# Optimization experiments

Hardware: AMD Instinct MI355X
Metric: run time of the kernel (lower is better)

Reference implementation:

```python
import math
import jax, jax.numpy as jnp
from jax import lax
import numpy as np

D_MODEL = 4096
BATCH = 2
SEQ = 4096
DEPTH = 1

MIX_WIDTH = D_MODEL
ML_HEADS = 8
ML_DV = MIX_WIDTH // 2 // ML_HEADS
ML_DQK = ML_DV // 2
ML_WIDTH = ML_HEADS * ML_DV
ML_QK_WIDTH = ML_HEADS * ML_DQK
ML_CHUNK = 64
ML_CONV = 4
NSA_HEADS = 16
NSA_HD = (MIX_WIDTH - ML_WIDTH) // NSA_HEADS
NSA_GROUPS = 4
NSA_HPG = NSA_HEADS // NSA_GROUPS
NSA_WIDTH = NSA_HEADS * NSA_HD
NSA_KV_WIDTH = NSA_GROUPS * NSA_HD
CMP_STRIDE = 16
CMP_LEN = 2 * CMP_STRIDE
CMP_HIDDEN = 2 * NSA_HD
SEL_LEN = 64
SEL_TOPK = 16
SEL_QBLOCK = 64
WIN = 512
WIN_QBLOCK = 128
N_BRANCH = 3
REL_BUCKETS = 32
REL_MAX_DIST = 128
PLE_DIM = 256
EPS = 1e-6
NEG_INF = -1e30
FORCE_SCORE = 1e4
IN_SPLITS = (ML_QK_WIDTH, ML_QK_WIDTH, ML_WIDTH, ML_WIDTH, ML_WIDTH, ML_HEADS, ML_HEADS,
             NSA_WIDTH, NSA_KV_WIDTH, NSA_KV_WIDTH, NSA_KV_WIDTH, NSA_KV_WIDTH,
             NSA_KV_WIDTH, NSA_KV_WIDTH, NSA_HEADS * N_BRANCH, NSA_WIDTH)
IN_WIDTH = sum(IN_SPLITS)


def _split(u, widths):
    offs = np.cumsum(widths)[:-1].tolist()
    return jnp.split(u, offs, axis=-1)


def _rmsnorm(x, w):
    xf = x.astype(jnp.float32)
    y = xf * lax.rsqrt(jnp.mean(xf * xf, axis=-1, keepdims=True) + EPS)
    return (y * w.astype(jnp.float32)).astype(x.dtype)


def _causal_conv(x, w):
    K, S = w.shape[0], x.shape[1]
    xp = jnp.pad(x, ((0, 0), (K - 1, 0), (0, 0)))
    return sum(xp[:, j:j + S] * w[j] for j in range(K))


def _rel_bucket(dist):
    n = jnp.maximum(dist, 0)
    max_exact = REL_BUCKETS // 2
    nf = jnp.maximum(n, 1).astype(jnp.float32)
    large = max_exact + (jnp.log(nf / max_exact) / math.log(REL_MAX_DIST / max_exact)
                         * (REL_BUCKETS - max_exact)).astype(jnp.int32)
    large = jnp.minimum(large, REL_BUCKETS - 1)
    return jnp.where(n < max_exact, n, large)


def _masked_softmax(scores, mask):
    s = jnp.where(mask, scores, NEG_INF)
    return jnp.where(mask, jax.nn.softmax(s, axis=-1), 0.0)


def _mlstm(q, k, v, log_i, log_f):
    B, S, NH, _ = q.shape
    nc = S // ML_CHUNK

    def to_chunks(a):
        a = a.astype(jnp.float32).reshape((B, nc, ML_CHUNK) + a.shape[2:])
        return jnp.swapaxes(jnp.moveaxis(a, 1, 0), 2, 3)

    tril = jnp.tril(jnp.ones((ML_CHUNK, ML_CHUNK), dtype=bool))

    def step(carry, xs):
        C, n, m = carry
        qc, kc, vc, li, lf = xs
        b = jnp.cumsum(lf, axis=-1)
        D = jnp.where(tril, b[..., :, None] - b[..., None, :] + li[..., None, :], -jnp.inf)
        a = b + m[..., None]
        m_t = jnp.maximum(a, jnp.max(D, axis=-1))
        Dw = jnp.exp(D - m_t[..., None])
        inter = jnp.exp(a - m_t)
        sc = jnp.einsum('bhtd,bhsd->bhts', qc, kc) * Dw
        num = inter[..., None] * jnp.einsum('bhtd,bhdv->bhtv', qc, C) + jnp.einsum('bhts,bhsv->bhtv', sc, vc)
        den = inter * jnp.einsum('bhtd,bhd->bht', qc, n) + jnp.sum(sc, axis=-1)
        h = num / jnp.maximum(jnp.abs(den), jnp.exp(-m_t))[..., None]
        bL = b[..., -1]
        w = bL[..., None] - b + li
        m_new = jnp.maximum(bL + m, jnp.max(w, axis=-1))
        wk = jnp.exp(w - m_new[..., None])
        decay = jnp.exp(bL + m - m_new)
        C_new = decay[..., None, None] * C + jnp.einsum('bhs,bhsd,bhsv->bhdv', wk, kc, vc)
        n_new = decay[..., None] * n + jnp.einsum('bhs,bhsd->bhd', wk, kc)
        return (C_new, n_new, m_new), h

    init = (jnp.zeros((B, NH, ML_DQK, ML_DV), jnp.float32),
            jnp.zeros((B, NH, ML_DQK), jnp.float32),
            jnp.zeros((B, NH), jnp.float32))
    _, h = lax.scan(step, init, (to_chunks(q), to_chunks(k), to_chunks(v),
                                 to_chunks(log_i), to_chunks(log_f)))
    h = jnp.moveaxis(jnp.swapaxes(h, 2, 3), 0, 1)
    return h.reshape(B, S, NH, ML_DV)


def _compress(x, pe, w1, w2):
    B, S, G, hd = x.shape
    seg = x.reshape(B, S // CMP_STRIDE, CMP_STRIDE, G, hd)
    blk = jnp.concatenate([seg[:, :-1], seg[:, 1:]], axis=2) + pe[:, None, :]
    blk = jnp.moveaxis(blk, 2, 3).reshape(B, -1, G, CMP_LEN * hd)
    return jax.nn.silu(blk @ w1) @ w2


def _nsa(q, kc, vc, ks, vs, kwin, vwin, g, q_norm_w, k_norm_w,
         pe_k, pe_v, k_w1, k_w2, v_w1, v_w2, rel_bias):
    B, S = q.shape[:2]
    G, Hg, hd = NSA_GROUPS, NSA_HPG, NSA_HD
    scale = hd ** -0.5
    t = jnp.arange(S)
    qg = _rmsnorm(q.reshape(B, S, G, Hg, hd), q_norm_w)

    kcmp = _rmsnorm(_compress(kc.reshape(B, S, G, hd), pe_k, k_w1, k_w2), k_norm_w[0])
    vcmp = _compress(vc.reshape(B, S, G, hd), pe_v, v_w1, v_w2)
    n_cmp = S // CMP_STRIDE - 1
    cmp_start = jnp.arange(n_cmp) * CMP_STRIDE
    dist_c = t[:, None] - (cmp_start + CMP_LEN - 1)[None, :]
    bias_c = rel_bias[_rel_bucket(dist_c)].reshape(S, n_cmp, G, Hg).transpose(2, 3, 0, 1)
    sc = jnp.einsum('bsghd,bcgd->bghsc', qg, kcmp).astype(jnp.float32) * scale + bias_c.astype(jnp.float32)
    p_c = _masked_softmax(sc, dist_c >= 0)
    o_c = jnp.einsum('bghsc,bcgd->bsghd', p_c.astype(vcmp.dtype), vcmp)

    n_sel = S // SEL_LEN
    sel_start = jnp.arange(n_sel) * SEL_LEN
    overlap = ((cmp_start[:, None] < sel_start[None, :] + SEL_LEN)
               & (cmp_start[:, None] + CMP_LEN > sel_start[None, :])).astype(jnp.float32)
    imp = jnp.einsum('bghsc,cn->bgsn', p_c, overlap)
    cur = (t // SEL_LEN)[:, None]
    blk_i = jnp.arange(n_sel)[None, :]
    forced = (blk_i == 0) | (blk_i == cur) | (blk_i == cur - 1)
    imp = jnp.where(forced, FORCE_SCORE, imp)
    imp = jnp.where(blk_i > cur, NEG_INF, imp)
    k_top = min(SEL_TOPK, n_sel)
    _, idx = lax.top_k(imp, k_top)

    ks_b = _rmsnorm(ks.reshape(B, n_sel, SEL_LEN, G, hd), k_norm_w[1]).transpose(0, 3, 1, 2, 4)
    vs_b = vs.reshape(B, n_sel, SEL_LEN, G, hd).transpose(0, 3, 1, 2, 4)
    nqb = S // SEL_QBLOCK
    q_blocks = jnp.moveaxis(qg.reshape(B, nqb, SEL_QBLOCK, G, Hg, hd), 1, 0)
    idx_blocks = idx.reshape(B, G, nqb, SEL_QBLOCK, k_top).transpose(2, 0, 1, 3, 4)
    t_blocks = t.reshape(nqb, SEL_QBLOCK)
    tbl = rel_bias.reshape(REL_BUCKETS, G, Hg).transpose(1, 0, 2)
    bi = jnp.arange(B)[:, None, None, None]
    gi = jnp.arange(G)[None, :, None, None]
    n_keys = k_top * SEL_LEN

    def sel_block(args):
        qb, ib, tb = args
        kg = ks_b[bi, gi, ib].reshape(B, G, SEL_QBLOCK, n_keys, hd)
        vg = vs_b[bi, gi, ib].reshape(B, G, SEL_QBLOCK, n_keys, hd)
        pos = (ib[..., None] * SEL_LEN + jnp.arange(SEL_LEN)).reshape(B, G, SEL_QBLOCK, n_keys)
        dist = tb[:, None] - pos
        bias = jnp.moveaxis(tbl[gi, _rel_bucket(dist)], -1, 2)
        s = jnp.einsum('bqghd,bgqkd->bghqk', qb, kg).astype(jnp.float32) * scale + bias.astype(jnp.float32)
        pr = _masked_softmax(s, (dist >= 0)[:, :, None])
        return jnp.einsum('bghqk,bgqkd->bqghd', pr.astype(vg.dtype), vg)

    o_s = lax.map(sel_block, (q_blocks, idx_blocks, t_blocks))
    o_s = jnp.moveaxis(o_s, 0, 1).reshape(B, S, G, Hg, hd)

    nwb = S // WIN_QBLOCK
    n_back = WIN // WIN_QBLOCK

    def band(a):
        ap = jnp.pad(a, ((0, 0), (WIN, 0), (0, 0), (0, 0))).reshape(B, nwb + n_back, WIN_QBLOCK, G, hd)
        return jnp.concatenate([ap[:, j:j + nwb] for j in range(n_back + 1)], axis=2)

    kwb = band(_rmsnorm(kwin.reshape(B, S, G, hd), k_norm_w[2]))
    vwb = band(vwin.reshape(B, S, G, hd))
    qw = qg.reshape(B, nwb, WIN_QBLOCK, G, Hg, hd)
    kw_len = (n_back + 1) * WIN_QBLOCK
    qi = jnp.arange(WIN_QBLOCK)
    ki = jnp.arange(kw_len)
    dist_w = qi[:, None] + WIN - ki[None, :]
    k_abs = jnp.arange(nwb)[:, None, None] * WIN_QBLOCK - WIN + ki[None, None, :]
    mask_w = (dist_w >= 0) & (dist_w < WIN) & (k_abs >= 0)
    bias_w = rel_bias[_rel_bucket(dist_w)].reshape(WIN_QBLOCK, kw_len, G, Hg).transpose(2, 3, 0, 1)
    s = jnp.einsum('bnqghd,bnkgd->bnghqk', qw, kwb).astype(jnp.float32) * scale + bias_w.astype(jnp.float32)
    pr = _masked_softmax(s, mask_w[None, :, None, None])
    o_w = jnp.einsum('bnghqk,bnkgd->bnqghd', pr.astype(vwb.dtype), vwb).reshape(B, S, G, Hg, hd)

    gs = jax.nn.sigmoid(g.reshape(B, S, G, Hg, N_BRANCH))
    o = gs[..., 0:1] * o_c + gs[..., 1:2] * o_s + gs[..., 2:3] * o_w
    return o.reshape(B, S, NSA_WIDTH)


def setup_inputs(seed: int = 0) -> dict:
    key = jax.random.key(seed)
    ks = jax.random.split(key, 20)
    L = DEPTH

    def nrm(k, shape, s):
        return s * jax.random.normal(k, shape, jnp.float32)

    return {
        'x': nrm(ks[0], (BATCH, SEQ, D_MODEL), 1.0),
        'p': nrm(ks[1], (DEPTH, BATCH, SEQ, PLE_DIM), 1.0),
        'norm_w': 1.0 + nrm(ks[2], (L, D_MODEL), 0.05),
        'w_in': nrm(ks[3], (L, D_MODEL, IN_WIDTH), D_MODEL ** -0.5),
        'ml_conv_w': nrm(ks[4], (L, ML_CONV, 2 * ML_QK_WIDTH), ML_CONV ** -0.5),
        'ml_i_bias': nrm(ks[5], (L, ML_HEADS), 0.1),
        'ml_f_bias': 3.0 + nrm(ks[6], (L, ML_HEADS), 0.5),
        'ml_head_norm_w': 1.0 + nrm(ks[7], (L, ML_HEADS, ML_DV), 0.05),
        'nsa_q_norm_w': 1.0 + nrm(ks[8], (L, NSA_HD), 0.05),
        'nsa_k_norm_w': 1.0 + nrm(ks[9], (L, N_BRANCH, NSA_HD), 0.05),
        'cmp_pe_k': nrm(ks[10], (L, CMP_LEN, NSA_HD), 0.1),
        'cmp_pe_v': nrm(ks[11], (L, CMP_LEN, NSA_HD), 0.1),
        'cmp_k_w1': nrm(ks[12], (L, CMP_LEN * NSA_HD, CMP_HIDDEN), (CMP_LEN * NSA_HD) ** -0.5),
        'cmp_k_w2': nrm(ks[13], (L, CMP_HIDDEN, NSA_HD), CMP_HIDDEN ** -0.5),
        'cmp_v_w1': nrm(ks[14], (L, CMP_LEN * NSA_HD, CMP_HIDDEN), (CMP_LEN * NSA_HD) ** -0.5),
        'cmp_v_w2': nrm(ks[15], (L, CMP_HIDDEN, NSA_HD), CMP_HIDDEN ** -0.5),
        'rel_bias': nrm(ks[16], (REL_BUCKETS, NSA_HEADS), 0.5),
        'w_out': nrm(ks[17], (L, MIX_WIDTH, D_MODEL), MIX_WIDTH ** -0.5),
        'ple_proj': nrm(ks[18], (L, PLE_DIM, D_MODEL), PLE_DIM ** -0.5),
        'ple_gate': nrm(ks[19], (L, D_MODEL, D_MODEL), D_MODEL ** -0.5),
    }


# ... rest of the reference not shown
```

## Files before the change

kernel.hip:

```cpp
#include <hip/hip_runtime.h>
#include <hip/hip_cooperative_groups.h>
#include <cstdio>
#include <cstdint>
namespace cg = cooperative_groups;

#define LAS __attribute__((address_space(3)))
typedef unsigned short bf16_t;
typedef short bf16x8 __attribute__((ext_vector_type(8)));
typedef short bf16x4 __attribute__((ext_vector_type(4)));
typedef float f32x4 __attribute__((ext_vector_type(4)));
typedef float f32x2 __attribute__((ext_vector_type(2)));
typedef unsigned u32x4 __attribute__((ext_vector_type(4)));
typedef unsigned u32x2 __attribute__((ext_vector_type(2)));

constexpr int DM = 4096, NB = 2, SEQ = 4096, MTOK = NB * SEQ;
constexpr int INW = 15424;
constexpr int UW = 12288;
constexpr int UQ = 0, UK = 1024, UO = 2048, UZ = 4096, UNQ = 6144, UKC = 8192, UVC = 8704, UKS = 9216, UKW = 9728, UNZ = 10240;
constexpr int WT_SMALL = 12288;
constexpr int WT_T = 12544;
constexpr int WT_ROWS = 15616;
constexpr int TV = 0, TVS = 2048, TVW = 2560, TROWS = 3072;
constexpr float EPS = 1e-6f;

// ... 669 lines not shown

struct ConvW { f32x4 w0[4], w1[4]; };
__device__ __forceinline__ void conv_load_w(const Params& P, int chan0, ConvW& cw) {
#pragma unroll
    for (int j = 0; j < 4; ++j) { cw.w0[j] = *(const f32x4*)(P.conv_w + j * 2048 + chan0); cw.w1[j] = *(const f32x4*)(P.conv_w + j * 2048 + chan0 + 4); }
}
__device__ __forceinline__ void conv_load_x(const Params& P, int b, int spos, int ucol0, u32x4 (&raw)[4]) {
#pragma unroll
    for (int j = 0; j < 4; ++j) { const int ts = spos - 3 + j, tc = ts < 0 ? 0 : ts; raw[j] = *(const u32x4*)(P.U() + (size_t)(b * SEQ + tc) * UW + ucol0); }
}
__device__ __forceinline__ void conv_apply(const ConvW& cw, const u32x4 (&raw)[4], int spos, float (&o)[8]) {
#pragma unroll
    for (int e = 0; e < 8; ++e) o[e] = 0.f;
#pragma unroll
    for (int j = 0; j < 4; ++j) {
        const float z = (spos - 3 + j) < 0 ? 0.f : 1.f;
        o[0] += z * cw.w0[j][0] * bflo(raw[j].x); o[1] += z * cw.w0[j][1] * bfhi(raw[j].x); o[2] += z * cw.w0[j][2] * bflo(raw[j].y); o[3] += z * cw.w0[j][3] * bfhi(raw[j].y);
        o[4] += z * cw.w1[j][0] * bflo(raw[j].z); o[5] += z * cw.w1[j][1] * bfhi(raw[j].z); o[6] += z * cw.w1[j][2] * bflo(raw[j].w); o[7] += z * cw.w1[j][3] * bfhi(raw[j].w);
    }
#pragma unroll
    for (int e = 0; e < 8; ++e) o[e] = siluf_(o[e]);
}

__device__ __forceinline__ void ml_step1(const Params& P, LAS unsigned char* lds_, int task) {
    LAS unsigned char* lds = opq(lds_);
    const int tid = opaque_tid(), lane = tid & 63, wave = tid >> 6, q4 = lane >> 4, l15 = lane & 15, half = wave >> 2, hw = wave & 3, ht = tid & 255;
    const int ch = 2 * task + half;
    const int bh = ch >> 6, c = ch & 63, b = bh >> 3, h = bh & 7, tok0 = b * SEQ + c * 64;
    LAS bf16_t* kT = (LAS bf16_t*)(lds + half * 18944);
    LAS float* wk = (LAS float*)(lds + half * 18944 + 18432);
    if (hw == 0) {
        const float fi = P.small()[(size_t)(tok0 + lane) * 64 + h] + P.i_bias[h];
        const float ff = P.small()[(size_t)(tok0 + lane) * 64 + 8 + h] + P.f_bias[h];
        const float lf = fminf(ff, 0.f) - log1pf(expf(-fabsf(ff)));
        float bc = lf;
#pragma unroll
        for (int o = 1; o < 64; o <<= 1) { const float v = shfl_up_l(bc, o, lane); if (lane >= o) bc += v; }
        const float g = fi - bc; const float gm = wave_max(g);
        const float bL = __builtin_bit_cast(float, __builtin_amdgcn_readlane(__builtin_bit_cast(int, bc), 63));
        wk[lane] = expf(g - gm);
        P.mb()[(size_t)bh * SEQ + c * 64 + lane] = bc; P.mg()[(size_t)bh * SEQ + c * 64 + lane] = g;
        if (lane == 0) { P.cbL()[ch] = bL; P.cgmax()[ch] = gm; }
    }
    float kv[4][8];
    { ConvW cw; conv_load_w(P, 1024 + h * 128 + (ht & 15) * 8, cw);
      u32x4 raw[4][4];
#pragma unroll
      for (int i = 0; i < 4; ++i) { const int id = ht + 256 * i, s = id >> 4, d8 = id & 15; conv_load_x(P, b, c * 64 + s, UK + h * 128 + d8 * 8, raw[i]); }
#pragma unroll
      for (int i = 0; i < 4; ++i) { const int id = ht + 256 * i, s = id >> 4; conv_apply(cw, raw[i], c * 64 + s, kv[i]); } }
    __syncthreads();
#pragma unroll
    for (int i = 0; i < 4; ++i) {
        const int id = ht + 256 * i, s = id >> 4, d8 = id & 15;
        const float sc = wk[s] * 0.08838834764831845f;
#pragma unroll
        for (int e = 0; e < 8; ++e) kT[(d8 * 8 + e) * 72 + s] = (bf16_t)f2bf(kv[i][e] * sc);
    }
    __syncthreads();
    if (ht < 128) { float s = 0.f; for (int j = 0; j < 64; ++j) s += bf2f(kT[ht * 72 + j]); P.dn()[(size_t)ch * 128 + ht] = s; }
    bf16x8 af[2][2];
#pragma unroll
    for (int dt = 0; dt < 2; ++dt)
#pragma unroll
        for (int ks = 0; ks < 2; ++ks) af[dt][ks] = *(const LAS bf16x8*)(kT + (32 * hw + 16 * dt + l15) * 72 + 32 * ks + 8 * q4);
    const bf16_t* vbase = P.T() + (size_t)(TV + h * 256 + l15) * MTOK + tok0 + 8 * q4;
#pragma unroll 8
    for (int vt = 0; vt < 16; ++vt) {
        bf16x8 bfr[2];
#pragma unroll
        for (int ks = 0; ks < 2; ++ks) bfr[ks] = mk_frag(*(const u32x4*)(vbase + (size_t)(16 * vt) * MTOK + 32 * ks));
#pragma unroll
        for (int dt = 0; dt < 2; ++dt) {
            f32x4 acc = {0.f, 0.f, 0.f, 0.f};
#pragma unroll
            for (int ks = 0; ks < 2; ++ks) acc = MFMA16(af[dt][ks], bfr[ks], acc);
            u32x2 w; w.x = pk2(acc[0], acc[1]); w.y = pk2(acc[2], acc[3]);
            *(u32x2*)(P.dCt() + ((size_t)ch * 256 + 16 * vt + l15) * 128 + 32 * hw + 16 * dt + 4 * q4) = w;
        }
    }
    __syncthreads();
}

__device__ __forceinline__ void ml_step2(const Params& P, int bh, int part) {
    const int tid = opaque_tid(), lane = tid & 63; const size_t e4 = ((size_t)part * 512 + tid) * 4;
    const float bLl = P.cbL()[bh * 64 + lane], gml = P.cgmax()[bh * 64 + lane];
    float decl = 0.f, scl = 0.f, ml = 0.f;
    {
        float m = 0.f;
#pragma unroll
        for (int c = 0; c < 64; ++c) {
            const float bL = __builtin_bit_cast(float, __builtin_amdgcn_readlane(__builtin_bit_cast(int, bLl), c)), gm = __builtin_bit_cast(float, __builtin_amdgcn_readlane(__builtin_bit_cast(int, gml), c));
            const float mn = fmaxf(bL + m, bL + gm), dec = expf(bL + m - mn), sc = expf(bL + gm - mn);
            if (lane == c) { decl = dec; scl = sc; ml = m; }
            m = mn;
        }
    }
    if (part == 0 && tid < 64) P.cm()[bh * 64 + tid] = ml;
    const bool do_n = (part == 0 && tid < 128);
    f32x4 C = {0.f, 0.f, 0.f, 0.f}; float nn = 0.f;
    const bf16_t* __restrict__ dsrc = P.dCt() + (size_t)bh * 64 * 32768 + e4;
    bf16_t* __restrict__ cdst = P.Ct() + (size_t)bh * 64 * 32768 + e4;
    for (int c0 = 0; c0 < 64; c0 += 8) {
        u32x2 d[8]; float dnv[8];
#pragma unroll
        for (int i = 0; i < 8; ++i) { d[i] = *(const u32x2*)(dsrc + (size_t)(c0 + i) * 32768); dnv[i] = do_n ? P.dn()[(size_t)(bh * 64 + c0 + i) * 128 + tid] : 0.f; }
#pragma unroll
        for (int i = 0; i < 8; ++i) {
            const int c = c0 + i;
            { u32x2 w; w.x = pk2(C[0], C[1]); w.y = pk2(C[2], C[3]); *(u32x2*)(cdst + (size_t)c * 32768) = w; }
            if (do_n) P.nst()[(size_t)(bh * 64 + c) * 128 + tid] = nn;
            const float decc = __builtin_bit_cast(float, __builtin_amdgcn_readlane(__builtin_bit_cast(int, decl), c)), scc = __builtin_bit_cast(float, __builtin_amdgcn_readlane(__builtin_bit_cast(int, scl), c));
            C[0] = decc * C[0] + scc * bflo(d[i].x); C[1] = decc * C[1] + scc * bfhi(d[i].x); C[2] = decc * C[2] + scc * bflo(d[i].y); C[3] = decc * C[3] + scc * bfhi(d[i].y);
            nn = decc * nn + scc * dnv[i];
        }
    }
}

__device__ __forceinline__ void ml_step3(const Params& P, LAS unsigned char* lds_, int task) {
    LAS unsigned char* lds = opq(lds_);
    const int tid = opaque_tid(), lane = tid & 63, wave = tid >> 6, q4 = lane >> 4, l15 = lane & 15, half = wave >> 2, tq = wave & 3, ht = tid & 255;
    const int ch = 2 * task + half;
    const int bh = ch >> 6, c = ch & 63, b = bh >> 3, h = bh & 7, tok0 = b * SEQ + c * 64;
    LAS unsigned char* hl = lds + half * 36864;
    LAS bf16_t* qs = (LAS bf16_t*)hl;
    LAS bf16_t* ks_ = (LAS bf16_t*)(hl + 17408);
    LAS float* fb = (LAS float*)(hl + 34816);
    LAS float* fg = fb + 64;
    LAS float* fpm = fb + 128;
#pragma unroll
    for (int isk = 0; isk < 2; ++isk) {
        ConvW cw; conv_load_w(P, isk * 1024 + h * 128 + (ht & 15) * 8, cw);
        u32x4 raw[4][4];
#pragma unroll
        for (int i = 0; i < 4; ++i) { const int id = ht + 256 * i, s = id >> 4, d8 = id & 15; conv_load_x(P, b, c * 64 + s, (isk ? UK : UQ) + h * 128 + d8 * 8, raw[i]); }
#pragma unroll
        for (int i = 0; i < 4; ++i) { const int id = ht + 256 * i, s = id >> 4, d8 = id & 15;
            float o[8]; conv_apply(cw, raw[i], c * 64 + s, o);
            const float sc = isk ? 0.08838834764831845f : 1.f;
            u32x4 w; w.x = pk2(o[0] * sc, o[1] * sc); w.y = pk2(o[2] * sc, o[3] * sc); w.z = pk2(o[4] * sc, o[5] * sc); w.w = pk2(o[6] * sc, o[7] * sc);
            *(LAS u32x4*)((isk ? ks_ : qs) + s * 136 + d8 * 8) = w; }
    }
    if (tq == 0) {
        const float bc = P.mb()[(size_t)bh * SEQ + c * 64 + lane], g = P.mg()[(size_t)bh * SEQ + c * 64 + lane];
        float pm = g;
#pragma unroll
        for (int o = 1; o < 64; o <<= 1) { const float v = shfl_up_l(pm, o, lane); if (lane >= o) pm = fmaxf(pm, v); }
        fb[lane] = bc; fg[lane] = g; fpm[lane] = pm;
    }
    const float m_c = P.cm()[ch];
    const int t = 16 * tq + l15;
    const size_t tok = (size_t)(tok0 + t);
    __syncthreads();
    bf16x8 qf[4];
#pragma unroll
    for (int ks = 0; ks < 4; ++ks) qf[ks] = *(const LAS bf16x8*)(qs + t * 136 + 32 * ks + 8 * q4);
    const float Mt = fmaxf(m_c, fpm[t]);
    float sc[4][4]; float rowsum = 0.f;
#pragma unroll
    for (int st = 0; st < 4; ++st) {
        f32x4 a = {0.f, 0.f, 0.f, 0.f};
#pragma unroll
        for (int ks = 0; ks < 4; ++ks) { const bf16x8 kf = *(const LAS bf16x8*)(ks_ + (16 * st + l15) * 136 + 32 * ks + 8 * q4); a = MFMA16(kf, qf[ks], a); }
#pragma unroll
        for (int r = 0; r < 4; ++r) { const int s = 16 * st + 4 * q4 + r; const float v = (s <= t) ? a[r] * __expf(fg[s] - Mt) : 0.f; sc[st][r] = v; rowsum += v; }
    }
    rowsum = xq_sum(rowsum);
    bf16x8 pf[2];
#pragma unroll
    for (int k2 = 0; k2 < 2; ++k2) { u32x4 w; w.x = pk2(sc[2 * k2][0], sc[2 * k2][1]); w.y = pk2(sc[2 * k2][2], sc[2 * k2][3]); w.z = pk2(sc[2 * k2 + 1][0], sc[2 * k2 + 1][1]); w.w = pk2(sc[2 * k2 + 1][2], sc[2 * k2 + 1][3]); pf[k2] = mk_frag(w); }
    float qn = 0.f;
    { const float* np = P.nst() + (size_t)ch * 128;
#pragma unroll
      for (int ks = 0; ks < 4; ++ks) { const f32x4 n0 = *(const f32x4*)(np + 32 * ks + 8 * q4), n1 = *(const f32x4*)(np + 32 * ks + 8 * q4 + 4);
          const u32x4 qw = __builtin_bit_cast(u32x4, qf[ks]);
          qn += bflo(qw.x) * n0[0] + bfhi(qw.x) * n0[1] + bflo(qw.y) * n0[2] + bfhi(qw.y) * n0[3] + bflo(qw.z) * n1[0] + bfhi(qw.z) * n1[1] + bflo(qw.w) * n1[2] + bfhi(qw.w) * n1[3]; }
      qn = xq_sum(qn); }
    const float inter = __expf(m_c - Mt);
    const float den = inter * qn + rowsum;
    const float inv = 1.f / fmaxf(fabsf(den), __expf(-(fb[t] + Mt)));
    f32x4 hv[16]; float ss = 0.f;
    const bf16_t* vbase = P.T() + (size_t)(TV + h * 256 + l15) * MTOK + tok0 + 4 * q4;
    const bf16_t* cbase = P.Ct() + ((size_t)ch * 256 + l15) * 128 + 8 * q4;
#pragma unroll
    for (int vb = 0; vb < 4; ++vb) {
        u32x4 cfr[4][4]; u32x2 vfr[4][2][2];
#pragma unroll
        for (int v = 0; v < 4; ++v) { const int vt = 4 * vb + v;
#pragma unroll
            for (int ks = 0; ks < 4; ++ks) cfr[v][ks] = *(const u32x4*)(cbase + (size_t)(16 * vt) * 128 + 32 * ks);
#pragma unroll
            for (int k2 = 0; k2 < 2; ++k2) { const bf16_t* vp = vbase + (size_t)(16 * vt) * MTOK + 32 * k2; vfr[v][k2][0] = *(const u32x2*)vp; vfr[v][k2][1] = *(const u32x2*)(vp + 16); } }
        __builtin_amdgcn_sched_barrier(0);
#pragma unroll
        for (int v = 0; v < 4; ++v) { const int vt = 4 * vb + v;
            f32x4 a1 = {0.f, 0.f, 0.f, 0.f}, a2 = {0.f, 0.f, 0.f, 0.f};
#pragma unroll
            for (int ks = 0; ks < 4; ++ks) a1 = MFMA16(mk_frag(cfr[v][ks]), qf[ks], a1);
#pragma unroll
            for (int k2 = 0; k2 < 2; ++k2) a2 = MFMA16(mk_frag2(vfr[v][k2][0], vfr[v][k2][1]), pf[k2], a2);
#pragma unroll
            for (int r = 0; r < 4; ++r) { const float hh = (inter * a1[r] + a2[r]) * inv; hv[vt][r] = hh; ss += hh * hh; } }
        __builtin_amdgcn_sched_barrier(0);
    }
    ss = xq_sum(ss);
    const float rstd = __builtin_amdgcn_rsqf(ss * (1.f / 256.f) + EPS);
    {
        u32x2 owv[16], zwv[16]; f32x4 nwv[16];
#pragma unroll
        for (int vt = 0; vt < 16; ++vt) { const int v = 16 * vt + 4 * q4;
            owv[vt] = *(const u32x2*)(P.U() + tok * UW + UO + h * 256 + v); zwv[vt] = *(const u32x2*)(P.U() + tok * UW + UZ + h * 256 + v); nwv[vt] = *(const f32x4*)(P.hnorm_w + h * 256 + v); }
        __builtin_amdgcn_sched_barrier(0);
#pragma unroll
        for (int vt = 0; vt < 16; ++vt) {
            const int v = 16 * vt + 4 * q4;
            const u32x2 ow = owv[vt], zw = zwv[vt]; const f32x4 nw = nwv[vt];
            const float o0 = bflo(ow.x), o1 = bfhi(ow.x), o2 = bflo(ow.y), o3 = bfhi(ow.y), z0 = bflo(zw.x), z1 = bfhi(zw.x), z2 = bflo(zw.y), z3 = bfhi(zw.y);
            const float y0 = hv[vt][0] * rstd * nw[0] * sigmoidf_(o0) * siluf_(z0), y1 = hv[vt][1] * rstd * nw[1] * sigmoidf_(o1) * siluf_(z1);
            const float y2 = hv[vt][2] * rstd * nw[2] * sigmoidf_(o2) * siluf_(z2), y3 = hv[vt][3] * rstd * nw[3] * sigmoidf_(o3) * siluf_(z3);
            u32x2 w; w.x = pk2(y0, y1); w.y = pk2(y2, y3);
            *(u32x2*)(P.y() + tok * DM + h * 256 + v) = w;
        }
    }
    __syncthreads();
}

constexpr float LOG2E = 1.4426950408889634f;
__device__ __forceinline__ void cmp_gemm_task(const Params& P, LAS unsigned char* lds, int unit) {
    pg8::SchedC S; S.U = (const char*)P.U(); S.w1k = (const char*)P.w1kT(); S.w1v = (const char*)P.w1vT(); S.ukc = UKC; S.uvc = UVC; S.unit = unit;
    EpiZ E{P.Z()};
    pg8::gemm_cmp<EpiZ>(lds, S, E);
    __syncthreads();
}
__device__ __forceinline__ void cmp_task(const Params& P, LAS unsigned char* lds_, int task) {
    LAS unsigned char* lds = opq(lds_);
    const int tid = opaque_tid(), lane = tid & 63, wave = tid >> 6, q4 = lane >> 4, l15 = lane & 15;
    const int kv = task & 1, bg = (task >> 1) & 7, it = task >> 4;
    LAS float* cs = (LAS float*)lds;
    LAS bf16_t* H1 = (LAS bf16_t*)(lds + 16384);
    LAS float* O2 = (LAS float*)(lds + 33280);
    const bf16_t* w2T = kv ? P.w2vT() : P.w2kT();
    if (tid < 256) { const float* cp = P.cpart() + (size_t)kv * 64 * 256 + tid; float s = 0.f;
#pragma unroll 16
        for (int kb = 0; kb < 64; ++kb) s += cp[kb * 256];
        cs[tid] = s; }
    __syncthreads();
    { const int m = tid >> 4, n0 = (tid & 15) * 16, i = 32 * it + m, i1 = i + 1 > 255 ? 255 : i + 1;
      const float* z0 = P.Z() + ((size_t)(kv * 8 + bg) * 256 + i) * 512 + n0; const float* z1 = P.Z() + ((size_t)(kv * 8 + bg) * 256 + i1) * 512 + 256 + n0;
#pragma unroll
      for (int j = 0; j < 4; ++j) { const f32x4 a = *(const f32x4*)(z0 + 4 * j), b = *(const f32x4*)(z1 + 4 * j), c = *(const LAS f32x4*)(cs + n0 + 4 * j);
          u32x2 w; w.x = pk2(siluf_(a[0] + b[0] + c[0]), siluf_(a[1] + b[1] + c[1])); w.y = pk2(siluf_(a[2] + b[2] + c[2]), siluf_(a[3] + b[3] + c[3]));
          *(LAS u32x2*)(H1 + m * 264 + n0 + 4 * j) = w; } }
    __syncthreads();
    {
        f32x4 a2[2] = {(f32x4){0.f, 0.f, 0.f, 0.f}, (f32x4){0.f, 0.f, 0.f, 0.f}};
#pragma unroll
        for (int ks = 0; ks < 8; ++ks) {
            const bf16x8 af = mk_frag(*(const u32x4*)(w2T + (size_t)(16 * wave + l15) * 256 + 32 * ks + 8 * q4));
#pragma unroll
            for (int mt = 0; mt < 2; ++mt) { const bf16x8 bf = *(const LAS bf16x8*)(H1 + (16 * mt + l15) * 264 + 32 * ks + 8 * q4); a2[mt] = MFMA16(af, bf, a2[mt]); }
        }
#pragma unroll
        for (int mt = 0; mt < 2; ++mt) *(LAS f32x4*)(O2 + (16 * mt + l15) * 132 + 16 * wave + 4 * q4) = a2[mt];
    }
    __syncthreads();
    if (kv == 0) {
        const int m = 4 * wave + q4, i = 32 * it + m;
        const LAS float* op = O2 + m * 132 + 8 * l15; float v[8]; float ss = 0.f;
#pragma unroll
        for (int e = 0; e < 8; ++e) { v[e] = op[e]; ss += v[e] * v[e]; }
        ss += __shfl_xor(ss, 1); ss += __shfl_xor(ss, 2); ss += __shfl_xor(ss, 4); ss += __shfl_xor(ss, 8);
        const float rstd = (i == 255) ? 0.f : __builtin_amdgcn_rsqf(ss * (1.f / 128.f) + EPS);
        const f32x4 w0 = *(const f32x4*)(P.knorm_w + 8 * l15), w1 = *(const f32x4*)(P.knorm_w + 8 * l15 + 4);
        u32x4 w; w.x = pk2(v[0] * rstd * w0[0], v[1] * rstd * w0[1]); w.y = pk2(v[2] * rstd * w0[2], v[3] * rstd * w0[3]);
        w.z = pk2(v[4] * rstd * w1[0], v[5] * rstd * w1[1]); w.w = pk2(v[6] * rstd * w1[2], v[7] * rstd * w1[3]);
        *(u32x4*)(P.kcmp() + ((size_t)bg * 256 + i) * 128 + 8 * l15) = w;
    } else {
        const int d = tid >> 2, ms = (tid & 3) * 8; float v[8];
#pragma unroll
        for (int e = 0; e < 8; ++e) v[e] = (32 * it + ms + e == 255) ? 0.f : O2[(ms + e) * 132 + d];
        u32x4 w; w.x = pk2(v[0], v[1]); w.y = pk2(v[2], v[3]); w.z = pk2(v[4], v[5]); w.w = pk2(v[6], v[7]);
        *(u32x4*)(P.vcmpT() + ((size_t)bg * 128 + d) * 256 + 32 * it + ms) = w;
    }
    __syncthreads();
}

__device__ __forceinline__ void ksnorm_task(const Params& P, int task) {
    const int tid = opaque_tid(), l16 = tid & 15, r0 = tid >> 4;
    const f32x4 w0 = *(const f32x4*)(P.knorm_w + 128 + 8 * l16), w1 = *(const f32x4*)(P.knorm_w + 128 + 8 * l16 + 4);
#pragma unroll 4
    for (int p = 0; p < 16; ++p) {
        const int row = 32 * p + r0, tok = 128 * task + (row >> 2), g = row & 3;
        bf16_t* ptr = P.U() + (size_t)tok * UW + UKS + g * 128 + 8 * l16;
        const u32x4 raw = *(const u32x4*)ptr;
        float v[8] = {bflo(raw.x), bfhi(raw.x), bflo(raw.y), bfhi(raw.y), bflo(raw.z), bfhi(raw.z), bflo(raw.w), bfhi(raw.w)};
        float ss = 0.f;
#pragma unroll
        for (int e = 0; e < 8; ++e) ss += v[e] * v[e];
        ss = row16_sum(ss);
        const float rstd = __builtin_amdgcn_rsqf(ss * (1.f / 128.f) + EPS);
        u32x4 o; o.x = pk2(v[0] * rstd * w0[0], v[1] * rstd * w0[1]); o.y = pk2(v[2] * rstd * w0[2], v[3] * rstd * w0[3]);
        o.z = pk2(v[4] * rstd * w1[0], v[5] * rstd * w1[1]); o.w = pk2(v[6] * rstd * w1[2], v[7] * rstd * w1[3]);
        *(u32x4*)ptr = o;
    }
}

__device__ __forceinline__ int rel_bucket(int n) {
    if (n < 16) return n;
    int v = 16 + (int)(logf((float)n * (1.f / 16.f)) / 2.0794415416798357f * 16.f);
    return v > 31 ? 31 : v;
}

__device__ __forceinline__ unsigned cvtpk(float lo, float hi) { return pk2(lo, hi); }
template <int MODE>
__device__ __forceinline__ void attn_task(const Params& P, LAS unsigned char* lds_, int bg, int qb) {
    LAS unsigned char* lds = opq(lds_);
    const int tid = opaque_tid(), lane = tid & 63, wave = tid >> 6, q4 = lane >> 4, l15 = lane & 15;
    const int b = bg >> 2, g = bg & 3, hd = wave >> 1, qhalf = wave & 1, head = g * 4 + hd;
    LAS float* tab = (LAS float*)(lds + 35840);
    LAS float* imps = (LAS float*)(lds + 38912);
    LAS unsigned* um = (LAS unsigned*)(lds + 104448);
    for (int i = tid; i < 4 * 129; i += 512) { const int hh = i / 129, dd = i % 129; tab[hh * 132 + dd] = P.rel_bias[rel_bucket(dd) * 16 + g * 4 + hh] * LOG2E; }
    bf16x8 qf[2][4];
#pragma unroll
    for (int qt = 0; qt < 2; ++qt) {
        const size_t tok = (size_t)b * SEQ + 64 * qb + 32 * qhalf + 16 * qt + l15;
        u32x4 raw[4]; float ss = 0.f;
#pragma unroll
        for (int ks = 0; ks < 4; ++ks) { raw[ks] = *(const u32x4*)(P.U() + tok * UW + UNQ + head * 128 + 32 * ks + 8 * q4);
            const float a0 = bflo(raw[ks].x), a1 = bfhi(raw[ks].x), a2 = bflo(raw[ks].y), a3 = bfhi(raw[ks].y), a4 = bflo(raw[ks].z), a5 = bfhi(raw[ks].z), a6 = bflo(raw[ks].w), a7 = bfhi(raw[ks].w);
            ss += a0 * a0 + a1 * a1 + a2 * a2 + a3 * a3 + a4 * a4 + a5 * a5 + a6 * a6 + a7 * a7; }
        ss = xq_sum(ss);
        const float sc = __builtin_amdgcn_rsqf(ss * (1.f / 128.f) + EPS) * (0.08838834764831845f * LOG2E);
#pragma unroll
        for (int ks = 0; ks < 4; ++ks) { const f32x4 w0 = *(const f32x4*)(P.qnorm_w + 32 * ks + 8 * q4), w1 = *(const f32x4*)(P.qnorm_w + 32 * ks + 8 * q4 + 4);
            u32x4 w; w.x = cvtpk(bflo(raw[ks].x) * sc * w0[0], bfhi(raw[ks].x) * sc * w0[1]); w.y = cvtpk(bflo(raw[ks].y) * sc * w0[2], bfhi(raw[ks].y) * sc * w0[3]);
            w.z = cvtpk(bflo(raw[ks].z) * sc * w1[0], bfhi(raw[ks].z) * sc * w1[1]); w.w = cvtpk(bflo(raw[ks].w) * sc * w1[2], bfhi(raw[ks].w) * sc * w1[3]);
            qf[qt][ks] = mk_frag(w); }
    }
    unsigned long long smask[2] = {0ull, 0ull};
    if (MODE == 2) {
#pragma unroll
        for (int qt = 0; qt < 2; ++qt) smask[qt] = P.sel()[(size_t)bg * SEQ + 64 * qb + 32 * qhalf + 16 * qt + l15];
    }
    f32x4 ao[8][2]; f32x4 ai[4][2];
#pragma unroll
    for (int dt = 0; dt < 8; ++dt) { ao[dt][0] = (f32x4){0.f, 0.f, 0.f, 0.f}; ao[dt][1] = (f32x4){0.f, 0.f, 0.f, 0.f}; }
#pragma unroll
    for (int nt = 0; nt < 4; ++nt) { ai[nt][0] = (f32x4){0.f, 0.f, 0.f, 0.f}; ai[nt][1] = (f32x4){0.f, 0.f, 0.f, 0.f}; }
    float mrun[2] = {-1e30f, -1e30f}, lsum[2] = {0.f, 0.f};
    unsigned long long rem;
    if (MODE == 0) { const int jl = qb - 8 < 0 ? 0 : qb - 8; rem = ((2ull << qb) - 1ull) & ~((1ull << jl) - 1ull); }
    else if (MODE == 1) { rem = (2ull << ((4 * qb + 2) >> 6)) - 1ull; }
    else { rem = P.selu()[bg * 64 + qb] & ((2ull << qb) - 1ull); }
    const int krow = tid >> 4, kc16 = tid & 15, vrow = tid >> 3, vc8 = tid & 7;
    const bf16_t* kbase = (MODE == 1) ? P.kcmp() + ((size_t)bg * 256 + krow) * 128 + 8 * kc16 : P.U() + ((size_t)b * SEQ + krow) * UW + (MODE == 0 ? UKW : UKS) + g * 128 + 8 * kc16;
    const size_t kstride = (MODE == 1) ? (size_t)32 * 128 : (size_t)32 * UW;
// ... 610 lines not shown
```

Before: 1.800 ms.

## Stage mLSTM C-state and V tiles through double-buffered LDS with cooperative loads

Replaces the per-lane direct global reads of the chunk state C and the V tiles in the mLSTM output stage with cooperative, coalesced 16-byte loads that are staged into double-buffered LDS. The next block's loads are prefetched into registers while the current block is computed. MFMA fragments are then read from padded LDS rows. This removes the strided, partially coalesced global accesses and the duplicate reads across waves, at the cost of extra __syncthreads, higher LDS usage and the risk of colliding with other users of the reused LDS regions.

```diff
diff --git a/kernel.hip b/kernel.hip
--- a/kernel.hip
+++ b/kernel.hip
@@ -845,6 +845,15 @@
     const int t = 16 * tq + l15;
     const size_t tok = (size_t)(tok0 + t);
     __syncthreads();
+    u32x4 cst[4], vst[2];
+#define ML3_LOAD(B) do { \
+        _Pragma("unroll") for (int i = 0; i < 4; ++i) { const int id = ht + 256 * i; cst[i] = *(const u32x4*)(P.Ct() + ((size_t)ch * 256 + 64 * (B) + (id >> 4)) * 128 + 8 * (id & 15)); } \
+        _Pragma("unroll") for (int i = 0; i < 2; ++i) { const int id = ht + 256 * i; vst[i] = *(const u32x4*)(P.T() + (size_t)(TV + h * 256 + 64 * (B) + (id >> 3)) * MTOK + tok0 + 8 * (id & 7)); } } while (0)
+#define ML3_SB(BUF) ((BUF) ? hl : lds + 73728 + half * 28672)
+#define ML3_WRITE(BUF) do { LAS bf16_t* cts_ = (LAS bf16_t*)ML3_SB(BUF); LAS bf16_t* vts_ = (LAS bf16_t*)(ML3_SB(BUF) + 17408); \
+        _Pragma("unroll") for (int i = 0; i < 4; ++i) { const int id = ht + 256 * i; *(LAS u32x4*)(cts_ + (id >> 4) * 136 + 8 * (id & 15)) = cst[i]; } \
+        _Pragma("unroll") for (int i = 0; i < 2; ++i) { const int id = ht + 256 * i; *(LAS u32x4*)(vts_ + (id >> 3) * 72 + 8 * (id & 7)) = vst[i]; } } while (0)
+    ML3_LOAD(0);
     bf16x8 qf[4];
 #pragma unroll
     for (int ks = 0; ks < 4; ++ks) qf[ks] = *(const LAS bf16x8*)(qs + t * 136 + 32 * ks + 8 * q4);
@@ -873,29 +882,27 @@
     const float den = inter * qn + rowsum;
     const float inv = 1.f / fmaxf(fabsf(den), __expf(-(fb[t] + Mt)));
     f32x4 hv[16]; float ss = 0.f;
-    const bf16_t* vbase = P.T() + (size_t)(TV + h * 256 + l15) * MTOK + tok0 + 4 * q4;
-    const bf16_t* cbase = P.Ct() + ((size_t)ch * 256 + l15) * 128 + 8 * q4;
+    __syncthreads();
 #pragma unroll
     for (int vb = 0; vb < 4; ++vb) {
-        u32x4 cfr[4][4]; u32x2 vfr[4][2][2];
-#pragma unroll
-        for (int v = 0; v < 4; ++v) { const int vt = 4 * vb + v;
-#pragma unroll
-            for (int ks = 0; ks < 4; ++ks) cfr[v][ks] = *(const u32x4*)(cbase + (size_t)(16 * vt) * 128 + 32 * ks);
-#pragma unroll
-            for (int k2 = 0; k2 < 2; ++k2) { const bf16_t* vp = vbase + (size_t)(16 * vt) * MTOK + 32 * k2; vfr[v][k2][0] = *(const u32x2*)vp; vfr[v][k2][1] = *(const u32x2*)(vp + 16); } }
-        __builtin_amdgcn_sched_barrier(0);
+        ML3_WRITE(vb & 1);
+        if (vb < 3) ML3_LOAD(vb + 1);
+        __syncthreads();
+        const LAS bf16_t* cts = (const LAS bf16_t*)ML3_SB(vb & 1) + l15 * 136 + 8 * q4;
+        const LAS bf16_t* vts = (const LAS bf16_t*)(ML3_SB(vb & 1) + 17408) + l15 * 72 + 4 * q4;
 #pragma unroll
         for (int v = 0; v < 4; ++v) { const int vt = 4 * vb + v;
             f32x4 a1 = {0.f, 0.f, 0.f, 0.f}, a2 = {0.f, 0.f, 0.f, 0.f};
 #pragma unroll
-            for (int ks = 0; ks < 4; ++ks) a1 = MFMA16(mk_frag(cfr[v][ks]), qf[ks], a1);
-#pragma unroll
-            for (int k2 = 0; k2 < 2; ++k2) a2 = MFMA16(mk_frag2(vfr[v][k2][0], vfr[v][k2][1]), pf[k2], a2);
+            for (int ks = 0; ks < 4; ++ks) a1 = MFMA16(*(const LAS bf16x8*)(cts + (16 * v) * 136 + 32 * ks), qf[ks], a1);
+#pragma unroll
+            for (int k2 = 0; k2 < 2; ++k2) { const LAS bf16_t* vp = vts + (16 * v) * 72 + 32 * k2; a2 = MFMA16(mk_frag2(*(const LAS u32x2*)vp, *(const LAS u32x2*)(vp + 16)), pf[k2], a2); }
 #pragma unroll
             for (int r = 0; r < 4; ++r) { const float hh = (inter * a1[r] + a2[r]) * inv; hv[vt][r] = hh; ss += hh * hh; } }
-        __builtin_amdgcn_sched_barrier(0);
-    }
+    }
+#undef ML3_LOAD
+#undef ML3_SB
+#undef ML3_WRITE
     ss = xq_sum(ss);
     const float rstd = __builtin_amdgcn_rsqf(ss * (1.f / 256.f) + EPS);
     {
```

Result: no change. 1.766 ms (-1.9%).
